# Optimization experiments

Measured on AMD Instinct MI355X. Metric: run time of the kernel, lower is better.

The kernel has to match this reference:

```python
import math
import jax
import jax.numpy as jnp
from jax import lax
import numpy as np

D_MODEL = 2048
BATCH = 4
SEQ = 2048
DEPTH = 2

GRID_W = 64
CTX_LEN = 256
HEAD_DIM = 128
HY_WIDTH = D_MODEL // 4
HY_SHORT = 3
HY_FILTER_HIDDEN = 64
HY_POS_BANDS = 16
HY_POS_EMB = 1 + 2 * HY_POS_BANDS
HY_DECAY_TARGET = 1e-2
HY_FAST_DECAY = 0.3
HY_SLOW_DECAY = 1.5
MLA_HEADS = (D_MODEL // 2) // HEAD_DIM
MLA_NOPE = HEAD_DIM
MLA_ROPE = 64
MLA_V = HEAD_DIM
Q_LORA = 3 * D_MODEL // 8
KV_LORA = D_MODEL // 4
MLA_BLOCK = 128
MLA_SCALE = (MLA_NOPE + MLA_ROPE) ** -0.5
NA_HEADS = (D_MODEL // 4) // HEAD_DIM
NA_KH = 8
NA_KW = 16
NA_QB = 16
NA_KB = 2 * NA_KW
NA_SCALE = HEAD_DIM ** -0.5
FFN_HIDDEN = ((8 * D_MODEL + 3 * 256 - 1) // (3 * 256)) * 256
ROPE_THETA = 10000.0
RMS_EPS = 1e-6
MASK_VALUE = -1e30
IN_SPLITS = (3 * HY_WIDTH, Q_LORA, KV_LORA, MLA_ROPE, 3 * NA_HEADS * HEAD_DIM)
IN_COLS = sum(IN_SPLITS)


def rmsnorm(x, g):
    xf = x.astype(jnp.float32)
    y = xf * lax.rsqrt(jnp.mean(xf * xf, axis=-1, keepdims=True) + RMS_EPS)
    return (y * g.astype(jnp.float32)).astype(x.dtype)


def modulate(x, g, shift, scale):
    return rmsnorm(x, g) * (1 + scale) + shift


def split_in(p):
    idx = [int(i) for i in np.cumsum(IN_SPLITS)[:-1]]
    return jnp.split(p, idx, axis=-1)


def axial_rope(n_tok):
    t = jnp.arange(n_tok)
    row = (t // GRID_W).astype(jnp.float32)
    col = (t % GRID_W).astype(jnp.float32)
    n_freq = MLA_ROPE // 4
    inv = ROPE_THETA ** (-jnp.arange(n_freq, dtype=jnp.float32) / n_freq)
    ang = jnp.concatenate([row[:, None] * inv, col[:, None] * inv], axis=-1)
    return jnp.cos(ang), jnp.sin(ang)


def apply_rope(x, cos, sin):
    half = x.shape[-1] // 2
    xf = x.astype(jnp.float32)
    x1, x2 = xf[..., :half], xf[..., half:]
    return jnp.concatenate([x1 * cos - x2 * sin, x2 * cos + x1 * sin], axis=-1).astype(x.dtype)


def short_conv(u, w, b):
    n = u.shape[1]
    up = jnp.pad(u, ((0, 0), (1, 1), (0, 0)))
    return up[:, :n] * w[0] + up[:, 1:n + 1] * w[1] + up[:, 2:] * w[2] + b


def hyena_filters(n, f_w1, f_b1, f_w2, f_b2, f_w3, f_freq):
    pos = jnp.arange(n, dtype=jnp.float32)
    t = jnp.linspace(0.0, 1.0, n, dtype=jnp.float32)
    bands = jnp.linspace(1e-4, HY_POS_BANDS - 1, HY_POS_BANDS, dtype=jnp.float32)
    ang = (2.0 * math.pi / n) * pos[:, None] * bands[None, :]
    z = jnp.concatenate([t[:, None], jnp.cos(ang), -jnp.sin(ang)], axis=-1)
    fr = f_freq.astype(jnp.float32)
    h = jnp.sin(fr * (z @ f_w1.astype(jnp.float32) + f_b1.astype(jnp.float32)))
    h = jnp.sin(fr * (h @ f_w2.astype(jnp.float32) + f_b2.astype(jnp.float32)))
    h = h @ f_w3.astype(jnp.float32)
    deltas = jnp.abs(jnp.linspace(math.log(HY_DECAY_TARGET) / HY_FAST_DECAY, math.log(HY_DECAY_TARGET) / HY_SLOW_DECAY, HY_WIDTH, dtype=jnp.float32))
    decay = jnp.exp(-t[:, None] * deltas[None, :])
    h = h.reshape(n, 2, HY_WIDTH) * decay[:, None, :]
    return h[:, 0], h[:, 1]


def hyena_mix(p, conv_w, conv_b, f_w1, f_b1, f_w2, f_b2, f_w3, f_freq, bias):
    n = p.shape[1]
    u = short_conv(p, conv_w, conv_b)
    v, x1, x2 = jnp.split(u, 3, axis=-1)
    h_fwd, h_bwd = hyena_filters(n, f_w1, f_b1, f_w2, f_b2, f_w3, f_freq)
    k_two = jnp.concatenate([h_fwd, jnp.zeros((1, HY_WIDTH), jnp.float32), h_bwd[:0:-1]], axis=0)
    zin = (x1 * v).astype(jnp.float32)
    y = jnp.fft.irfft(jnp.fft.rfft(zin, n=2 * n, axis=1) * jnp.fft.rfft(k_two, axis=0)[None], n=2 * n, axis=1)[:, :n]
    y = y + zin * bias.astype(jnp.float32)
    return (x2.astype(jnp.float32) * y).astype(p.dtype)


def mla_queries(cq, g_q, w_uq):
    b, n = cq.shape[0], cq.shape[1]
    q = (rmsnorm(cq, g_q) @ w_uq).reshape(b, n, MLA_HEADS, MLA_NOPE + MLA_ROPE)
    return q[..., :MLA_NOPE], q[..., MLA_NOPE:]


def mla_keys(ckv, g_kv, w_ukv):
    b, n = ckv.shape[0], ckv.shape[1]
    kv = (rmsnorm(ckv, g_kv) @ w_ukv).reshape(b, n, MLA_HEADS, MLA_NOPE + MLA_V)
    return kv[..., :MLA_NOPE], kv[..., MLA_NOPE:]


def mla_attend(qn, qr, kn, kr, v):
    s = jnp.einsum('bqhd,bkhd->bhqk', qn, kn) + jnp.einsum('bqhr,bkr->bhqk', qr, kr)
    p = jax.nn.softmax(s.astype(jnp.float32) * MLA_SCALE, axis=-1).astype(v.dtype)
    return jnp.einsum('bhqk,bkhd->bqhd', p, v)


def mla_latent(qn, qr, kn, kr, v):
    b, n = qn.shape[0], qn.shape[1]
    nb = n // MLA_BLOCK
    qn_b = jnp.moveaxis(qn.reshape(b, nb, MLA_BLOCK, MLA_HEADS, MLA_NOPE), 1, 0)
    qr_b = jnp.moveaxis(qr.reshape(b, nb, MLA_BLOCK, MLA_HEADS, MLA_ROPE), 1, 0)
    out = lax.map(lambda qq: mla_attend(qq[0], qq[1], kn, kr, v), (qn_b, qr_b))
    return jnp.moveaxis(out, 0, 1).reshape(b, n, MLA_HEADS * MLA_V)


def dense_attend(q, k, v, scale):
    s = jnp.einsum('bqhd,bkhd->bhqk', q, k).astype(jnp.float32) * scale
    p = jax.nn.softmax(s, axis=-1).astype(v.dtype)
    return jnp.einsum('bhqk,bkhd->bqhd', p, v)


def natten_latent(q, k, v, k_ctx, v_ctx, rpb):
    b, n_tok = q.shape[0], q.shape[1]
    rows = n_tok // GRID_W
    kh = min(NA_KH, rows)
    n_cb = GRID_W // NA_QB
    q_col = np.arange(GRID_W).reshape(n_cb, NA_QB)
    c_start = np.clip(q_col - NA_KW // 2, 0, GRID_W - NA_KW)
    k_col = np.clip(c_start[:, :1], 0, GRID_W - NA_KB) + np.arange(NA_KB)
    col_ok = (k_col[:, None, :] >= c_start[:, :, None]) & (k_col[:, None, :] < c_start[:, :, None] + NA_KW)
    col_idx = np.clip(k_col[:, None, :] - q_col[:, :, None] + NA_KW - 1, 0, 2 * NA_KW - 2)
    rpb_cols = rpb.astype(jnp.float32)[:, :, col_idx]
    qg = q.reshape(b, rows, GRID_W, NA_HEADS, HEAD_DIM)
    kg = k.reshape(b, rows, GRID_W, NA_HEADS, HEAD_DIM)
    vg = v.reshape(b, rows, GRID_W, NA_HEADS, HEAD_DIM)
    n_loc = kh * NA_KB

    def one_row(r):
        r0 = jnp.clip(r - kh // 2, 0, rows - kh)
        k_blk = lax.dynamic_slice_in_dim(kg, r0, kh, axis=1)[:, :, k_col]
        v_blk = lax.dynamic_slice_in_dim(vg, r0, kh, axis=1)[:, :, k_col]
        q_blk = lax.dynamic_index_in_dim(qg, r, axis=1, keepdims=False).reshape(b, n_cb, NA_QB, NA_HEADS, HEAD_DIM)
        s_loc = jnp.einsum('bnqhd,bknchd->bhnqkc', q_blk, k_blk).astype(jnp.float32) * NA_SCALE
        bias = jnp.take(rpb_cols, r0 + jnp.arange(kh) - r + NA_KH - 1, axis=1).transpose(0, 2, 3, 1, 4)
        s_loc = jnp.where(col_ok[:, :, None, :], s_loc + bias, MASK_VALUE)
        s_ctx = jnp.einsum('bnqhd,bchd->bhnqc', q_blk, k_ctx).astype(jnp.float32) * NA_SCALE
        s_all = jnp.concatenate([s_loc.reshape(s_loc.shape[:4] + (n_loc,)), s_ctx], axis=-1)
        p = jax.nn.softmax(s_all, axis=-1).astype(v.dtype)
        p_loc = p[..., :n_loc].reshape(s_loc.shape)
        o = jnp.einsum('bhnqkc,bknchd->bnqhd', p_loc, v_blk) + jnp.einsum('bhnqc,bchd->bnqhd', p[..., n_loc:], v_ctx)
        return o.reshape(b, GRID_W, NA_HEADS, HEAD_DIM)

    out = lax.map(one_row, jnp.arange(rows))
    return jnp.moveaxis(out, 0, 1).reshape(b, n_tok, NA_HEADS * HEAD_DIM)


def swiglu(h, w_gate, w_up, w_down):
    return (jax.nn.silu(h @ w_gate) * (h @ w_up)) @ w_down


def trunk_layer(x, ctx, c, c_ctx, w_ada, b_ada, g_attn_pre, g_attn_post, g_ffn_pre, g_ffn_post, w_in,
                hy_conv_w, hy_conv_b, hy_f_w1, hy_f_b1, hy_f_w2, hy_f_b2, hy_f_w3, hy_f_freq, hy_bias,
                mla_g_q, mla_w_uq, mla_g_kv, mla_w_ukv, na_rpb, w_out, w_ffn_gate, w_ffn_up, w_ffn_down, ctx_out):
    b, n = x.shape[0], x.shape[1]
    n_ctx = ctx.shape[1]
    mx = [m[:, None, :] for m in jnp.split(jax.nn.silu(c) @ w_ada + b_ada, 6, axis=-1)]
    mc = [m[None, None, :] for m in jnp.split(jax.nn.silu(c_ctx) @ w_ada + b_ada, 6, axis=-1)]

    hx, cqx, ckvx, krx, nax = split_in(modulate(x, g_attn_pre, mx[0], mx[1]) @ w_in)
    hc, cqc, ckvc, krc, nac = split_in(modulate(ctx, g_attn_pre, mc[0], mc[1]) @ w_in)

    cos, sin = axial_rope(n)
    qn_x, qr_x = mla_queries(cqx, mla_g_q, mla_w_uq)
    qr_x = apply_rope(qr_x, cos[:, None, :], sin[:, None, :])
    kn_x, v_x = mla_keys(ckvx, mla_g_kv, mla_w_ukv)
    kr_x = apply_rope(krx, cos, sin)
    kn_c, v_c = mla_keys(ckvc, mla_g_kv, mla_w_ukv)
    mla_x = mla_latent(qn_x, qr_x, jnp.concatenate([kn_x, kn_c], axis=1), jnp.concatenate([kr_x, krc], axis=1),
                       jnp.concatenate([v_x, v_c], axis=1))

    q_na, k_na, v_na = [t.reshape(b, n, NA_HEADS, HEAD_DIM) for t in jnp.split(nax, 3, axis=-1)]
    qc_na, kc_na, vc_na = [t.reshape(b, n_ctx, NA_HEADS, HEAD_DIM) for t in jnp.split(nac, 3, axis=-1)]
    na_x = natten_latent(q_na, k_na, v_na, kc_na, vc_na, na_rpb)

    hy_args = (hy_conv_w, hy_conv_b, hy_f_w1, hy_f_b1, hy_f_w2, hy_f_b2, hy_f_w3, hy_f_freq, hy_bias)
    hy_x = hyena_mix(hx, *hy_args)

    y = jnp.concatenate([hy_x, mla_x, na_x], axis=-1) @ w_out
    x_new = x + mx[2] * rmsnorm(y, g_attn_post)
    x_new = x_new + mx[5] * rmsnorm(swiglu(modulate(x_new, g_ffn_pre, mx[3], mx[4]), w_ffn_gate, w_ffn_up, w_ffn_down), g_ffn_post)

    if ctx_out:
        qn_c, qr_c = mla_queries(cqc, mla_g_q, mla_w_uq)
        mla_c = mla_attend(qn_c, qr_c, kn_c, krc, v_c).reshape(b, n_ctx, MLA_HEADS * MLA_V)
        na_c = dense_attend(qc_na, kc_na, vc_na, NA_SCALE).reshape(b, n_ctx, NA_HEADS * HEAD_DIM)
        hy_c = hyena_mix(hc, *hy_args)
        yc = jnp.concatenate([hy_c, mla_c, na_c], axis=-1) @ w_out
        ctx = ctx + mc[2] * rmsnorm(yc, g_attn_post)
        ctx = ctx + mc[5] * rmsnorm(swiglu(modulate(ctx, g_ffn_pre, mc[3], mc[4]), w_ffn_gate, w_ffn_up, w_ffn_down), g_ffn_post)
    return x_new, ctx


def setup_inputs(seed: int = 0) -> dict:
    key = jax.random.key(seed)
    ks = iter(jax.random.split(key, 32))
    D = D_MODEL
# ... rest of the reference not shown
```

## Files before the change

kernel.hip:

```cpp
#include <hip/hip_runtime.h>
#include <hip/hip_cooperative_groups.h>
#include <cstdio>
#include <cstdint>
namespace cg = cooperative_groups;

#define LAS __attribute__((address_space(3)))
typedef unsigned short bf16_t;
typedef short bf16x8 __attribute__((ext_vector_type(8)));
typedef short s16x4 __attribute__((ext_vector_type(4)));
typedef float f32x4 __attribute__((ext_vector_type(4)));
typedef float f32x2 __attribute__((ext_vector_type(2)));
typedef float f32x16 __attribute__((ext_vector_type(16)));
typedef unsigned u32x4 __attribute__((ext_vector_type(4)));
typedef unsigned u32x2 __attribute__((ext_vector_type(2)));

constexpr int DM = 2048, NBATCH = 4, SEQ = 2048, CTXL = 256, NLAT = NBATCH * SEQ, NCTX = NBATCH * CTXL, TOK = NLAT + NCTX;
constexpr int INC = 4416, HYW = 512, QLORA = 768, KVLORA = 512, FF = 5632, ADA = 6 * DM;
constexpr int PRW = 3072;
constexpr int PR_KR = 1280, PR_NAQ = 1344, PR_NAK = 1856, PR_NAV = 2368;
constexpr float RMS_EPS = 1e-6f;
constexpr float MLA_SCALE = 0.07216878364870322f;
constexpr float NA_SCALE = 0.08838834764831845f;

constexpr size_t MiB = 1u << 20;
constexpr size_t WL_STRIDE = 98 * MiB;
constexpr size_t W_INR = 0, W_INH = 12 * MiB, W_UQ = 18 * MiB, W_UKV = 21 * MiB, W_OUT = 23 * MiB, W_GU = 31 * MiB, W_DN = 75 * MiB;
constexpr size_t A_H = 196 * MiB, A_YC = 232 * MiB, A_YF = 268 * MiB, A_XR = 340 * MiB, A_PR = 412 * MiB, A_PT = 466 * MiB, A_Q = 493 * MiB, A_KV = 520 * MiB, A_ACT = 412 * MiB;
constexpr size_t S_MOD = 556 * MiB, S_ROPE = 557 * MiB, S_SSQ = 558 * MiB, S_SSQY = 559 * MiB, S_FILT = 561 * MiB, S_FILTC = 578 * MiB, WS_NEED = 580 * MiB;
constexpr int FLEN = 2 * SEQ + 64, FLENC = 2 * CTXL + 64;

constexpr int LDS_BYTES = 147456;
#ifndef PHMASK
#define PHMASK 0xFFFFFFFFu
#endif
#define PH(n) ((PHMASK >> (n)) & 1u)

__device__ __forceinline__ unsigned cvt_pk_bf16(float lo, float hi) { unsigned r; asm volatile("v_cvt_pk_bf16_f32 %0, %1, %2" : "=v"(r) : "v"(lo), "v"(hi)); return r; }
__device__ __forceinline__ bf16_t f2bf(float f) { return (bf16_t)(cvt_pk_bf16(f, 0.f) & 0xffffu); }
__device__ __forceinline__ float bf2f(bf16_t h) { return __uint_as_float(((unsigned)h) << 16); }
__device__ __forceinline__ float wave_sum(float v) {
#pragma unroll
    for (int o = 1; o < 64; o <<= 1) v += __shfl_xor(v, o);
    return v;
}

namespace pg8 {
constexpr int BM = 256, BK = 64, HALF = 128, HTB = HALF * BK * 2, STAGE_BYTES = 8 * HTB, NXCD = 8, WGM = 8;
__host__ __device__ __forceinline__ int lds_byte(int r, int c) { const int st = (r >> 4) * 2 + (c >> 5), rr = r & 15, cc = c & 31, ob = rr * 64 + cc * 2; return st * 1024 + (ob ^ (((ob >> 9) & 1) << 5)); }
__host__ __device__ __forceinline__ void stage_rc(int b, int& R, int& C) { const int st = b / 1024, sb = b % 1024, swz = sb ^ (((sb >> 9) & 1) << 5); R = (st >> 1) * 16 + swz / 64; C = (st & 1) * 32 + (swz % 64) / 2; }
__host__ __device__ __forceinline__ int perm32(int rho) { const int n = rho >> 4, i = rho & 15; return 8 * (i >> 2) + 4 * n + (i & 3); }

struct Unit { int pm, pn; };
struct Gemm { const bf16_t* A; const bf16_t* Bt; int M, N, K, lda; };

struct StaticOrder {
    int nM, nN, nwg, G, c;
    __host__ __device__ void init(int M, int N, int G_, int c_) { nM = M / BM; nN = N / BM; nwg = nM * nN; G = G_; c = c_; }
    __host__ __device__ bool next(int i, Unit& u) const {
        const long L = (long)i * G + c; if (L >= nwg) return false;
        int wgid = (int)L; { const int q = nwg / NXCD, r = nwg % NXCD, xcd = wgid % NXCD, off = wgid / NXCD; wgid = (xcd < r ? xcd * (q + 1) : r * (q + 1) + (xcd - r) * q) + off; }
        const int nig = WGM * nN, gid = wgid / nig, fm = gid * WGM, gsz = (nM - fm) < WGM ? (nM - fm) : WGM;
        u.pm = fm + ((wgid % nig) % gsz); u.pn = (wgid % nig) / gsz; return true;
    }
};

template <class Epi>
__device__ __forceinline__ void gemm_phase(LAS unsigned char* lds, const Gemm g, const StaticOrder& S, const Epi& E) {
    int tid = threadIdx.x; asm volatile("" : "+v"(tid));
    const int wid = __builtin_amdgcn_readfirstlane(tid >> 6), lane = tid & 63, wr = wid >> 2, wc = wid & 3, fr = lane & 15, fq = lane >> 4;
    const int K = g.K, nt = K / BK;
    unsigned voffA[2], voffB[2];
#pragma unroll
    for (int i = 0; i < 2; ++i) { int R, C; stage_rc(tid * 16 + i * 8192, R, C); const int Rb = Epi::PERM ? ((R & ~31) + perm32(R & 31)) : R;
        voffA[i] = (unsigned)(R * g.lda + C) * 2u; voffB[i] = (unsigned)(Rb * K + C) * 2u; }
    const size_t kstep = (size_t)(BK * 2);
    const size_t hstepA = (size_t)HALF * g.lda * 2, hstepB = (size_t)HALF * K * 2;
    const size_t tstepA = 2 * hstepA, tstepB = 2 * hstepB;
    const unsigned ldsw = (unsigned)wid * 1024u;
    const int aoff = lds_byte(wr * 64 + fr, fq * 8), boff = lds_byte(wc * 32 + fr, fq * 8);
#define PG8_SA(b, h) (((b) * 2 + (h)) * HTB)
#define PG8_SB(b, h) ((4 + (b) * 2 + (h)) * HTB)
// ... 275 lines not shown
    bf16x8 vs0, vs1, ks0, ks1, kr0;
#define TOKOF(j) ((j) < a.n1 ? a.base1 + 64 * (j) : a.base2 + 64 * ((j) - a.n1))
#define SLOAD(j) do { const int t0_ = TOKOF(j); \
    vs0 = *(const bf16x8*)(a.V + (size_t)(t0_ + sr) * a.ldv + sc); vs1 = *(const bf16x8*)(a.V + (size_t)(t0_ + 32 + sr) * a.ldv + sc); \
    ks0 = *(const bf16x8*)(a.Kn + (size_t)(t0_ + sr) * a.ldk + sc); ks1 = *(const bf16x8*)(a.Kn + (size_t)(t0_ + 32 + sr) * a.ldk + sc); \
    if (DQK == 192) kr0 = *(const bf16x8*)(a.Kr + (size_t)(t0_ + krr) * a.ldkr + krc); } while (0)
#define SWRITE(b) do { *(bf16x8*)(V_lds + (b) * SHM_V + vst0) = vs0; *(bf16x8*)(V_lds + (b) * SHM_V + vst1) = vs1; \
    *(bf16x8*)(K_lds + (b) * SHM_K + KSWZ(sr, sc * 2)) = ks0; *(bf16x8*)(K_lds + (b) * SHM_K + KSWZ(32 + sr, sc * 2)) = ks1; \
    if (DQK == 192) *(bf16x8*)(K_lds + (b) * SHM_K + KSWZ(krr, 256 + krc * 2)) = kr0; } while (0)
#define QKT(P0, P1, b) do { P0 = f32x16{}; P1 = f32x16{}; const char* Ks_ = K_lds + (b) * SHM_K; \
    _Pragma("unroll") for (int d0 = 0; d0 < ND; ++d0) { const int cb = (d0 * 16 + hi * 8) * 2; \
      const bf16x8 b0_ = *(const bf16x8*)(Ks_ + KSWZ(r32, cb)); const bf16x8 b1_ = *(const bf16x8*)(Ks_ + KSWZ(32 + r32, cb)); \
      P0 = __builtin_amdgcn_mfma_f32_32x32x16_bf16(b0_, qr[d0], P0, 0, 0, 0); P1 = __builtin_amdgcn_mfma_f32_32x32x16_bf16(b1_, qr[d0], P1, 0, 0, 0); } } while (0)
#define MASK(P0, P1, j) do { if (NA && (j) >= a.n1) { const int rr_ = a.rlo + (j) - a.n1; const bool rowok_ = (rr_ >= r0w) && (rr_ < r0w + 8); \
      const int drow_ = min(max(rr_ - qr_row + 7, 0), 14) * 32; \
      _Pragma("unroll") for (int i = 0; i < 16; ++i) { const int kc_ = crow(i, hi); \
        { const bool ok_ = rowok_ && (kc_ >= csw) && (kc_ < csw + 16); const float bv_ = bt[drow_ + min(max(kc_ - qc + 15, 0), 30)]; P0[i] = ok_ ? P0[i] + bv_ : -INFINITY; } \
        { const int k2_ = kc_ + 32; const bool ok_ = rowok_ && (k2_ >= csw) && (k2_ < csw + 16); const float bv_ = bt[drow_ + min(max(k2_ - qc + 15, 0), 30)]; P1[i] = ok_ ? P1[i] + bv_ : -INFINITY; } } } } while (0)
#define RESC(al) do { if (__any((al) < 1.f)) { if (hi == 0) al_l[r32] = (al); asm volatile("s_waitcnt lgkmcnt(0)" ::: "memory"); \
    _Pragma("unroll") for (int d = 0; d < 4; ++d) _Pragma("unroll") for (int r = 0; r < 16; ++r) o[d][r] *= al_l[crow(r, hi)]; } } while (0)
    f32x16 p0, p1; float al; bf16x8 pa0, pa1, pa2, pa3; const int NT = a.nt;
    SLOAD(0); SWRITE(0); __syncthreads();
    for (int j = 0; j < NT; ++j) {
        const int cb_ = j & 1;
        if (j + 1 < NT) SLOAD(j + 1);
        SBAR(); QKT(p0, p1, cb_); MASK(p0, p1, j);
        partialSM(p0, p1, m_reg, al, C, thr);
        RESC(al);
        finishSM(p0, p1, al, l_reg, pa0, pa1, pa2, pa3); SBAR();
        pv_d0(o, vb0 + cb_ * SHM_V, pa0, pa1, pa2, pa3);
        if (j + 1 < NT) SWRITE(cb_ ^ 1);
        __syncthreads();
    }
    if (hi == 0) li_l[r32] = l_reg; asm volatile("s_waitcnt lgkmcnt(0)" ::: "memory");
    float rli[16];
#pragma unroll
    for (int r = 0; r < 16; ++r) rli[r] = __builtin_amdgcn_rcpf(li_l[crow(r, hi)]);
    bf16_t* Ow = a.O + (size_t)(wid * QBLK) * a.ldo;
#pragma unroll
    for (int r = 0; r < 16; ++r) { const int orow = crow(r, hi);
#pragma unroll
        for (int d0 = 0; d0 < 4; ++d0) Ow[(size_t)orow * a.ldo + d0 * 32 + r32] = f2bf(o[d0][r] * rli[r]); }
#undef KSWZ
#undef TOKOF
#undef SLOAD
#undef SWRITE
#undef QKT
#undef MASK
#undef RESC
}
#undef SBAR
}

struct Params { const float* in[29]; float* out; unsigned char* ws; };
enum { I_X = 0, I_C, I_CTX, I_CCTX, I_WADA, I_BADA, I_GAPRE, I_GAPOST, I_GFPRE, I_GFPOST, I_WIN, I_HCW, I_HCB, I_FW1, I_FB1, I_FW2, I_FB2, I_FW3, I_FFREQ, I_HBIAS,
       I_GQ, I_WUQ, I_GKV, I_WUKV, I_RPB, I_WOUT, I_WG, I_WU, I_WD };

__device__ __forceinline__ const float* INP(int i) { int j = i; asm volatile("" : "+s"(j)); return ((const float* const __attribute__((address_space(4)))*)__builtin_amdgcn_kernarg_segment_ptr())[j]; }
template <class Map>
__device__ __forceinline__ void transpose_item(const float* W, int K, int N, bf16_t* WT, const float* kscale, LAS float* scr, int item, int lane, const Map& map) {
    const int nblk = N / 32, kb = item / nblk, nb = item % nblk, k0 = 64 * kb, n0 = 32 * nb;
#pragma unroll 8
    for (int i = 0; i < 32; ++i) { const int kk = 2 * i + (lane >> 5); float v = W[(size_t)(k0 + kk) * N + n0 + (lane & 31)]; if (kscale) v *= kscale[k0 + kk]; scr[kk * 33 + (lane & 31)] = v; }
    asm volatile("s_waitcnt lgkmcnt(0)" ::: "memory");
    const int c = lane & 7;
#pragma unroll
    for (int j = 0; j < 4; ++j) { const int n = (lane >> 3) + 8 * j; const LAS float* s = scr + (8 * c) * 33 + n;
        u32x4 o; o.x = cvt_pk_bf16(s[0 * 33], s[1 * 33]); o.y = cvt_pk_bf16(s[2 * 33], s[3 * 33]); o.z = cvt_pk_bf16(s[4 * 33], s[5 * 33]); o.w = cvt_pk_bf16(s[6 * 33], s[7 * 33]);
        const int drow = map(n0 + n);
        if (drow >= 0) *(u32x4*)(WT + (size_t)drow * K + k0 + 8 * c) = o; }
    asm volatile("s_waitcnt lgkmcnt(0)" ::: "memory");
}
struct MapIdent { __device__ int operator()(int n) const { return n; } };
struct MapInH   { __device__ int operator()(int n) const { return n < 1536 ? n : -1; } };
struct MapInR   { __device__ int operator()(int n) const { if (n < 1536) return -1; const int r = n - 1536; if (r >= PR_KR && r < PR_KR + 64) { const int i = r - PR_KR; return PR_KR + (i < 32 ? 2 * i : 2 * (i - 32) + 1); } return r; } };
struct MapUQ    { __device__ int operator()(int n) const { const int h = n / 192, j = n % 192; if (j < 128) return n; const int i = j - 128; return h * 192 + 128 + (i < 32 ? 2 * i : 2 * (i - 32) + 1); } };
struct MapGate  { __device__ int operator()(int n) const { return 256 * (n >> 7) + (n & 127); } };
struct MapUp    { __device__ int operator()(int n) const { return 256 * (n >> 7) + 128 + (n & 127); } };

__global__ void __launch_bounds__(512, 2) fwd_mega(Params p) {
    extern __shared__ __attribute__((aligned(16))) unsigned char lds[];
    cg::grid_group grid = cg::this_grid();
    LAS unsigned char* ldsl = (LAS unsigned char*)lds;
    const int wave = __builtin_amdgcn_readfirstlane(threadIdx.x >> 6);
    const int G = gridDim.x, bx = blockIdx.x;
    const int vcu = (G % 8 == 0) ? (bx % 8) * (G / 8) + bx / 8 : bx;
    const int gw = vcu * 8 + wave, NGW = G * 8;
#define DECL_PTRS(L) unsigned char* ws = (unsigned char*)INP(30); asm volatile("" : "+s"(ws)); int tid = threadIdx.x; asm volatile("" : "+v"(tid)); const int lane = tid & 63; (void)lane; \
    float* MOD = (float*)(ws + S_MOD); float* ROPE = (float*)(ws + S_ROPE); float* SSQ = (float*)(ws + S_SSQ); float* SSQY = (float*)(ws + S_SSQY); \
    bf16_t* FILT = (bf16_t*)(ws + S_FILT); bf16_t* FILTC = (bf16_t*)(ws + S_FILTC); \
    bf16_t* Hb = (bf16_t*)(ws + A_H); bf16_t* YC = (bf16_t*)(ws + A_YC); float* YF = (float*)(ws + A_YF); float* XR = (float*)(ws + A_XR); \
    bf16_t* PR = (bf16_t*)(ws + A_PR); bf16_t* PT = (bf16_t*)(ws + A_PT); bf16_t* Qb = (bf16_t*)(ws + A_Q); bf16_t* KVb = (bf16_t*)(ws + A_KV); bf16_t* ACT = (bf16_t*)(ws + A_ACT); \
    unsigned char* wl = ws + (size_t)(L) * WL_STRIDE; const float* mod = MOD + (size_t)(L) * 5 * ADA; \
    (void)ROPE; (void)SSQ; (void)SSQY; (void)FILT; (void)FILTC; (void)Hb; (void)YC; (void)YF; (void)XR; (void)PR; (void)PT; (void)Qb; (void)KVb; (void)ACT; (void)wl; (void)mod;

    {
        DECL_PTRS(0)
        if (PH(14)) {
        LAS float* sS = (LAS float*)ldsl;
        LAS float* red = (LAS float*)(ldsl + 5 * 2048 * 4);
        for (int i = tid; i < 5 * DM; i += 512) { const int m = i / DM, k = i % DM; const float v = (m < 4) ? INP(I_C)[m * DM + k] : INP(I_CCTX)[k]; sS[i] = v / (1.0f + __expf(-v)); }
        __syncthreads();
        for (int item = vcu; item < 2 * (ADA / 32); item += G) {
            const int l = item / (ADA / 32), n0 = (item % (ADA / 32)) * 32;
            const float* W = INP(I_WADA) + (size_t)l * DM * ADA + n0 + (lane & 31);
            float acc[5] = {0.f, 0.f, 0.f, 0.f, 0.f};
            const int kbase = wave * 256 + (lane >> 5);
#pragma unroll 16
            for (int kk = 0; kk < 128; ++kk) { const int k = kbase + 2 * kk; const float w = W[(size_t)k * ADA];
#pragma unroll
                for (int m = 0; m < 5; ++m) acc[m] += sS[m * DM + k] * w; }
#pragma unroll
            for (int m = 0; m < 5; ++m) { acc[m] += __shfl_xor(acc[m], 32); if (lane < 32) red[(wave * 5 + m) * 32 + lane] = acc[m]; }
            __syncthreads();
            if (tid < 160) { const int m = tid >> 5, c = tid & 31; float s = 0.f;
#pragma unroll
                for (int w = 0; w < 8; ++w) s += red[(w * 5 + m) * 32 + c];
                MOD[((size_t)l * 5 + m) * ADA + n0 + c] = s + INP(I_BADA)[(size_t)l * ADA + n0 + c]; }
            __syncthreads();
        }
        }
        for (int i = bx * 512 + tid; i < SEQ * 32; i += G * 512) { const int t = i >> 5, f = i & 31; const float pos = (f < 16) ? (float)(t >> 6) : (float)(t & 63);
            const float inv = powf(10000.0f, -(float)(f & 15) / 16.0f); const float ang = pos * inv; ROPE[2 * i] = cosf(ang); ROPE[2 * i + 1] = sinf(ang); }
        for (int l = 0; l < 2; ++l) { u32x4* z = (u32x4*)(ws + l * WL_STRIDE + W_INR + (size_t)2880 * DM * 2); const int n16 = 192 * DM * 2 / 16;
            for (int i = bx * 512 + tid; i < n16; i += G * 512) z[i] = (u32x4){0u, 0u, 0u, 0u}; }
        for (int i = bx * 512 + tid; i < 2 * HYW * 2 * 128; i += G * 512) {
            const int s = i & 127, cd = i >> 7, d = (cd & 1) * 4; bf16_t* f = FILT + (size_t)cd * FLEN;
            if (s < 64) { if (s <= d + 32) f[s] = 0; } else { const int ii = FLEN - 128 + s; if (ii >= d + 2 * SEQ + 32) f[ii] = 0; } }
        for (int i = bx * 512 + tid; i < HYW * 2 * 128; i += G * 512) {
            const int s = i & 127, cd = i >> 7, d = (cd & 1) * 4; bf16_t* f = FILTC + (size_t)cd * FLENC;
            if (s < 64) { if (s <= d + 32) f[s] = 0; } else { const int ii = FLENC - 128 + s; if (ii >= d + 2 * CTXL + 32) f[ii] = 0; } }
        __syncthreads();
        if (PH(15))
        {
            LAS float* hb = (LAS float*)(ldsl + wave * 16384);
            constexpr int ITEMS_LAT = (SEQ / 64) * 16, ITEMS_CTX = (CTXL / 64) * 16, NIT = 2 * ITEMS_LAT + ITEMS_CTX;
            for (int it = gw; it < NIT; it += NGW) {
                int set, r; if (it < ITEMS_LAT) { set = 0; r = it; } else if (it < 2 * ITEMS_LAT) { set = 1; r = it - ITEMS_LAT; } else { set = 2; r = it - 2 * ITEMS_LAT; }
                const int l = (set == 1) ? 1 : 0, n = (set == 2) ? CTXL : SEQ, pos = (r >> 4) * 64 + lane, c0 = (r & 15) * 64;
                const float* w1 = INP(I_FW1) + l * 33 * 64; const float* b1 = INP(I_FB1) + l * 64; const float* w2 = INP(I_FW2) + l * 64 * 64; const float* b2 = INP(I_FB2) + l * 64;
                const float* w3 = INP(I_FW3) + (size_t)l * 64 * 1024; const float* fr = INP(I_FFREQ) + l * 64;
                const float tt = (float)pos / (float)(n - 1);
                constexpr float INV2PI = 0.15915494309189535f;
                hb[lane] = tt;
#pragma unroll
                for (int i = 0; i < 16; ++i) { const float band = 1e-4f + (float)i * ((15.0f - 1e-4f) / 15.0f); const float rev = (float)pos * band / (float)n;
                    hb[(1 + i) * 64 + lane] = __builtin_amdgcn_cosf(rev); hb[(17 + i) * 64 + lane] = -__builtin_amdgcn_sinf(rev); }
                float h1[64];
#pragma unroll
                for (int j = 0; j < 64; ++j) h1[j] = b1[j];
                for (int i = 0; i < 33; ++i) { const float zi = hb[i * 64 + lane];
#pragma unroll
                    for (int j = 0; j < 64; ++j) h1[j] += zi * w1[i * 64 + j]; }
#pragma unroll
                for (int j = 0; j < 64; ++j) hb[j * 64 + lane] = __builtin_amdgcn_sinf(fr[j] * h1[j] * INV2PI);
#pragma unroll
                for (int j = 0; j < 64; ++j) h1[j] = b2[j];
                for (int i = 0; i < 64; ++i) { const float zi = hb[i * 64 + lane];
#pragma unroll
                    for (int j = 0; j < 64; ++j) h1[j] += zi * w2[i * 64 + j]; }
#pragma unroll
                for (int j = 0; j < 64; ++j) hb[j * 64 + lane] = __builtin_amdgcn_sinf(fr[j] * h1[j] * INV2PI);
#pragma unroll
                for (int j = 0; j < 64; ++j) h1[j] = 0.f;
                for (int i = 0; i < 64; ++i) { const float zi = hb[i * 64 + lane];
#pragma unroll
                    for (int j = 0; j < 64; ++j) h1[j] += zi * w3[i * 1024 + c0 + j]; }
                const bool bwd = c0 >= HYW; const int cb = bwd ? c0 - HYW : c0;
                bf16_t* F = (set == 2) ? FILTC : FILT + (size_t)l * HYW * 2 * FLEN; const int flen = (set == 2) ? FLENC : FLEN;
#pragma unroll
                for (int j = 0; j < 64; ++j) { const int c = cb + j;
                    const float delta = fabsf(-15.350567286626973f + (float)c * ((-3.0701134573253945f + 15.350567286626973f) / 511.0f));
                    const float kv = h1[j] * __expf(-tt * delta); const bf16_t kb = f2bf(kv);
                    bf16_t* f0 = F + (size_t)(c * 2) * flen;
                    if (!bwd) { f0[n + 32 - pos] = kb; f0[flen + 4 + n + 32 - pos] = kb; }
                    else if (pos >= 1) { f0[n + 32 + pos] = kb; f0[flen + 4 + n + 32 + pos] = kb; } }
            }
        }
        __syncthreads();
        if (PH(16))
        {
            LAS float* scr = (LAS float*)(ldsl + wave * 16384);
            constexpr int I_IN = 32 * (INC / 32), I_UQ = (QLORA / 64) * (1536 / 32), I_UKV = (KVLORA / 64) * (2048 / 32), I_OUT = 32 * 64, I_G = 32 * (FF / 32), I_D = (FF / 64) * 64;
            constexpr int PER_L = I_IN + I_UQ + I_UKV + I_OUT + 2 * I_G + I_D;
            for (int it = gw; it < 2 * PER_L; it += NGW) {
                const int l = it / PER_L; int r = it % PER_L; unsigned char* wl = ws + (size_t)l * WL_STRIDE;
                if (r < I_IN) { const int nb = r % (INC / 32); const float* W = INP(I_WIN) + (size_t)l * DM * INC;
                    if (nb < 48) transpose_item(W, DM, INC, (bf16_t*)(wl + W_INH), nullptr, scr, r, lane, MapInH()); else transpose_item(W, DM, INC, (bf16_t*)(wl + W_INR), nullptr, scr, r, lane, MapInR()); continue; } r -= I_IN;
                if (r < I_UQ) { transpose_item(INP(I_WUQ) + (size_t)l * QLORA * 1536, QLORA, 1536, (bf16_t*)(wl + W_UQ), INP(I_GQ) + l * QLORA, scr, r, lane, MapUQ()); continue; } r -= I_UQ;
                if (r < I_UKV) { transpose_item(INP(I_WUKV) + (size_t)l * KVLORA * 2048, KVLORA, 2048, (bf16_t*)(wl + W_UKV), INP(I_GKV) + l * KVLORA, scr, r, lane, MapIdent()); continue; } r -= I_UKV;
                if (r < I_OUT) { transpose_item(INP(I_WOUT) + (size_t)l * DM * DM, DM, DM, (bf16_t*)(wl + W_OUT), nullptr, scr, r, lane, MapIdent()); continue; } r -= I_OUT;
                if (r < I_G) { transpose_item(INP(I_WG) + (size_t)l * DM * FF, DM, FF, (bf16_t*)(wl + W_GU), nullptr, scr, r, lane, MapGate()); continue; } r -= I_G;
                if (r < I_G) { transpose_item(INP(I_WU) + (size_t)l * DM * FF, DM, FF, (bf16_t*)(wl + W_GU), nullptr, scr, r, lane, MapUp()); continue; } r -= I_G;
                transpose_item(INP(I_WD) + (size_t)l * FF * DM, FF, DM, (bf16_t*)(wl + W_DN), nullptr, scr, r, lane, MapIdent());
            }
        }
    }
    grid.sync();

    for (int l = 0; l < 2; ++l) {
        const int MR = (l == 0) ? TOK : NLAT;
        if (l == 0) {
            if (PH(1)) {
            DECL_PTRS(l)
            const float* gpre = INP(I_GAPRE);
            for (int row = gw; row < TOK; row += NGW) {
                const float* src = (row < NLAT) ? INP(I_X) + (size_t)row * DM : INP(I_CTX) + (size_t)(row - NLAT) * DM;
                const int bm = (row < NLAT) ? (row >> 11) : 4; const float* mrow = mod + (size_t)bm * ADA;
                f32x4 v[8]; float ss = 0.f;
#pragma unroll
                for (int j = 0; j < 8; ++j) { v[j] = *(const f32x4*)(src + 4 * lane + 256 * j); ss += pg8::dot4(v[j]); }
                const float rs = 1.0f / sqrtf(wave_sum(ss) * (1.0f / DM) + RMS_EPS);
#pragma unroll
                for (int j = 0; j < 8; ++j) { const int k = 4 * lane + 256 * j; const f32x4 gg = *(const f32x4*)(gpre + k), sh = *(const f32x4*)(mrow + k), sc = *(const f32x4*)(mrow + DM + k);
                    const f32x4 hh = v[j] * rs * gg * (sc + 1.0f) + sh; u32x2 w; w.x = cvt_pk_bf16(hh[0], hh[1]); w.y = cvt_pk_bf16(hh[2], hh[3]); *(u32x2*)(Hb + (size_t)row * DM + k) = w; }
            }
            }
            grid.sync();
        }
        if (PH(2)) {
            DECL_PTRS(l)
            { pg8::Gemm g{Hb, (const bf16_t*)(wl + W_INR), TOK, PRW, DM, DM}; pg8::StaticOrder S; S.init(TOK, PRW, G, bx); pg8::EpiPR E{PR, SSQ, ROPE}; pg8::gemm_phase(ldsl, g, S, E); }
            { pg8::Gemm g{(const bf16_t*)(wl + W_INH), Hb, 1536, TOK, DM, DM}; pg8::StaticOrder S; S.init(1536, TOK, G, (bx + 176) % G); pg8::EpiBf16 E{PT, TOK}; pg8::gemm_phase(ldsl, g, S, E); }
        }
        grid.sync();
        if (PH(3)) {
            DECL_PTRS(l)
            const int MQ = (l == 0) ? TOK : NLAT;
            { pg8::Gemm g{PR, (const bf16_t*)(wl + W_UQ), MQ, 1536, QLORA, PRW}; pg8::StaticOrder S; S.init(MQ, 1536, G, bx); pg8::EpiQ E{Qb, SSQ, ROPE}; pg8::gemm_phase(ldsl, g, S, E); }
            { pg8::Gemm g{PR + QLORA, (const bf16_t*)(wl + W_UKV), TOK, 2048, KVLORA, PRW}; pg8::StaticOrder S; S.init(TOK, 2048, G, (bx + 40) % G); pg8::EpiKV E{KVb, SSQ}; pg8::gemm_phase(ldsl, g, S, E); }
        }
        grid.sync();
        {
            DECL_PTRS(l)
            char* al = (char*)lds;
            if (PH(10))
            for (int uidx = vcu; uidx < 256; uidx += G) {
                const int bh = uidx >> 3, qb = uidx & 7, b = bh >> 3, h = bh & 7; const int row0 = b * SEQ + qb * 256;
                att::Args a; a.Q = Qb + (size_t)row0 * 1536 + h * 192; a.ldq = 1536; a.Kn = KVb + h * 256; a.ldk = 2048; a.Kr = PR + PR_KR; a.ldkr = PRW; a.V = KVb + h * 256 + 128; a.ldv = 2048;
                a.O = YC + (size_t)row0 * DM + 512 + h * 128; a.ldo = DM; a.nt = 36; a.n1 = 32; a.base1 = b * SEQ; a.base2 = NLAT + b * CTXL; a.scale = MLA_SCALE; a.g = 0; a.rlo = 0; a.bias = nullptr;
                att::unit<192, false>(a, al);
            }
            const float* rpb = INP(I_RPB) + (size_t)l * 4 * 15 * 31;
            if (PH(11))
            for (int uidx = vcu; uidx < 128; uidx += G) {
                const int bh = uidx >> 3, gq = uidx & 7, b = bh >> 2, h = bh & 3; const int row0 = b * SEQ + gq * 256;
                const int rlo = min(max(4 * gq - 4, 0), 24), nr = (gq == 0 || gq == 7) ? 8 : 12;
                att::Args a; a.Q = PR + (size_t)row0 * PRW + PR_NAQ + h * 128; a.ldq = PRW; a.Kn = PR + PR_NAK + h * 128; a.ldk = PRW; a.Kr = nullptr; a.ldkr = 0; a.V = PR + PR_NAV + h * 128; a.ldv = PRW;
                a.O = YC + (size_t)row0 * DM + 1536 + h * 128; a.ldo = DM; a.nt = 4 + nr; a.n1 = 4; a.base1 = NLAT + b * CTXL; a.base2 = b * SEQ + rlo * 64; a.scale = NA_SCALE; a.g = gq; a.rlo = rlo; a.bias = rpb + h * 15 * 31;
                att::unit<128, true>(a, al);
            }
            if (l == 0 && PH(12)) {
                for (int uidx = vcu; uidx < 32; uidx += G) { const int b = uidx >> 3, h = uidx & 7; const int row0 = NLAT + b * CTXL;
                    att::Args a; a.Q = Qb + (size_t)row0 * 1536 + h * 192; a.ldq = 1536; a.Kn = KVb + h * 256; a.ldk = 2048; a.Kr = PR + PR_KR; a.ldkr = PRW; a.V = KVb + h * 256 + 128; a.ldv = 2048;
                    a.O = YC + (size_t)row0 * DM + 512 + h * 128; a.ldo = DM; a.nt = 4; a.n1 = 4; a.base1 = row0; a.base2 = row0; a.scale = MLA_SCALE; a.g = 0; a.rlo = 0; a.bias = nullptr;
                    att::unit<192, false>(a, al); }
                for (int uidx = vcu; uidx < 16; uidx += G) { const int b = uidx >> 2, h = uidx & 3; const int row0 = NLAT + b * CTXL;
                    att::Args a; a.Q = PR + (size_t)row0 * PRW + PR_NAQ + h * 128; a.ldq = PRW; a.Kn = PR + PR_NAK + h * 128; a.ldk = PRW; a.Kr = nullptr; a.ldkr = 0; a.V = PR + PR_NAV + h * 128; a.ldv = PRW;
                    a.O = YC + (size_t)row0 * DM + 1536 + h * 128; a.ldo = DM; a.nt = 4; a.n1 = 4; a.base1 = row0; a.base2 = row0; a.scale = NA_SCALE; a.g = 0; a.rlo = 0; a.bias = nullptr;
                    att::unit<128, false>(a, al); }
            }
            if (PH(13)) {
                const float* cw = INP(I_HCW) + (size_t)l * 3 * 1536; const float* cb = INP(I_HCB) + (size_t)l * 1536; const float* hbias = INP(I_HBIAS) + (size_t)l * HYW;
                const int nunits = (l == 0) ? 2 * HYW : HYW;
                for (int uidx = (vcu + 128) % G; uidx < nunits; uidx += G) {
                    const int set = uidx >= HYW ? 1 : 0, c = uidx - set * HYW, n = set ? CTXL : SEQ, col0 = set ? NLAT : 0, LZ = n + 40, flen = set ? FLENC : FLEN;
                    const bf16_t* filt = set ? FILTC + (size_t)c * 2 * FLENC : FILT + ((size_t)l * HYW + c) * 2 * FLEN;
                    bf16_t* ZS = (bf16_t*)lds;
                    bf16_t* RF = ZS + 16 * LZ;
                    bf16_t* X2S = RF + 2 * flen;
                    __syncthreads();
                    for (int i = tid; i < (16 * LZ) / 8; i += 512) ((u32x4*)ZS)[i] = (u32x4){0u, 0u, 0u, 0u};
                    for (int i = tid; i < (2 * flen) / 8; i += 512) ((u32x4*)RF)[i] = ((const u32x4*)filt)[i];
                    __syncthreads();
                    const float wv0 = cw[c], wv1 = cw[1536 + c], wv2 = cw[3072 + c], bv = cb[c];
                    const float wa0 = cw[HYW + c], wa1 = cw[1536 + HYW + c], wa2 = cw[3072 + HYW + c], ba = cb[HYW + c];
                    const float wx0 = cw[2 * HYW + c], wx1 = cw[1536 + 2 * HYW + c], wx2 = cw[3072 + 2 * HYW + c], bx2 = cb[2 * HYW + c];
                    const bf16_t* pv_ = PT + (size_t)c * TOK + col0; const bf16_t* pa_ = PT + (size_t)(HYW + c) * TOK + col0; const bf16_t* px_ = PT + (size_t)(2 * HYW + c) * TOK + col0;
                    for (int i = tid; i < n; i += 512) {
                        const int b = i / (n / 4), s0 = (i % (n / 4)) * 4; const size_t off = (size_t)b * n + s0;
                        float v[6], x1[6], x2[6];
                        { const u32x2 w = *(const u32x2*)(pv_ + off); v[1] = bf2f(w.x & 0xffff); v[2] = bf2f(w.x >> 16); v[3] = bf2f(w.y & 0xffff); v[4] = bf2f(w.y >> 16);
                          v[0] = s0 > 0 ? bf2f(pv_[off - 1]) : 0.f; v[5] = s0 + 4 < n ? bf2f(pv_[off + 4]) : 0.f; }
                        { const u32x2 w = *(const u32x2*)(pa_ + off); x1[1] = bf2f(w.x & 0xffff); x1[2] = bf2f(w.x >> 16); x1[3] = bf2f(w.y & 0xffff); x1[4] = bf2f(w.y >> 16);
                          x1[0] = s0 > 0 ? bf2f(pa_[off - 1]) : 0.f; x1[5] = s0 + 4 < n ? bf2f(pa_[off + 4]) : 0.f; }
                        { const u32x2 w = *(const u32x2*)(px_ + off); x2[1] = bf2f(w.x & 0xffff); x2[2] = bf2f(w.x >> 16); x2[3] = bf2f(w.y & 0xffff); x2[4] = bf2f(w.y >> 16);
                          x2[0] = s0 > 0 ? bf2f(px_[off - 1]) : 0.f; x2[5] = s0 + 4 < n ? bf2f(px_[off + 4]) : 0.f; }
#pragma unroll
                        for (int e = 0; e < 4; ++e) {
                            const float uv = wv0 * v[e] + wv1 * v[e + 1] + wv2 * v[e + 2] + bv, ua = wa0 * x1[e] + wa1 * x1[e + 1] + wa2 * x1[e + 2] + ba, ux = wx0 * x2[e] + wx1 * x2[e + 1] + wx2 * x2[e + 2] + bx2;
                            const bf16_t zb = f2bf(ua * uv); const int s = s0 + e;
#pragma unroll
                            for (int sg = 0; sg < 4; ++sg) ZS[(sg * 4 + b) * LZ + s + 32 - sg] = zb;
                            X2S[b * n + s] = f2bf(ux);
                        }
                    }
                    __syncthreads();
                    const int NT0 = n / 128, TPW = NT0 >= 8 ? NT0 / 8 : 1, nks = (n + 32) / 32;
                    if (wave * TPW < NT0) {
                        const int rho = lane & 15, gq4 = lane >> 4, colb = (lane & 15) >> 2, sg = lane & 3;
                        const bf16_t* zrow = ZS + (sg * 4 + colb) * LZ + 8 * gq4;
                        f32x4 acc[2][2] = {{{0.f, 0.f, 0.f, 0.f}, {0.f, 0.f, 0.f, 0.f}}, {{0.f, 0.f, 0.f, 0.f}, {0.f, 0.f, 0.f, 0.f}}};
                        const int T0a = 128 * (wave * TPW);
                        const bf16_t* ra = RF + (n - T0a - 8 * rho + 8 * gq4);
                        for (int ks = 0; ks < nks; ++ks) {
                            const bf16x8 bfr = *(const bf16x8*)(zrow + 32 * ks);
                            const bf16x8 a00 = *(const bf16x8*)(ra + 32 * ks), a01 = *(const bf16x8*)(ra + flen + 32 * ks);
                            acc[0][0] = __builtin_amdgcn_mfma_f32_16x16x32_bf16(a00, bfr, acc[0][0], 0, 0, 0);
                            acc[0][1] = __builtin_amdgcn_mfma_f32_16x16x32_bf16(a01, bfr, acc[0][1], 0, 0, 0);
                            if (TPW == 2) {
                                const bf16x8 a10 = *(const bf16x8*)(ra - 128 + 32 * ks), a11 = *(const bf16x8*)(ra - 128 + flen + 32 * ks);
                                acc[1][0] = __builtin_amdgcn_mfma_f32_16x16x32_bf16(a10, bfr, acc[1][0], 0, 0, 0);
                                acc[1][1] = __builtin_amdgcn_mfma_f32_16x16x32_bf16(a11, bfr, acc[1][1], 0, 0, 0);
                            }
                        }
                        const float hb_ = hbias[c];
#pragma unroll
                        for (int ti = 0; ti < 2; ++ti) { if (ti < TPW) {
#pragma unroll
                            for (int di = 0; di < 2; ++di)
#pragma unroll
                                for (int rg = 0; rg < 4; ++rg) { const int t = T0a + 128 * ti + 8 * (4 * gq4 + rg) + 4 * di + sg;
                                    const float zt = bf2f(ZS[colb * LZ + t + 32]), x2v = bf2f(X2S[colb * n + t]);
                                    YC[(size_t)(col0 + colb * n + t) * DM + c] = f2bf(x2v * (acc[ti][di][rg] + zt * hb_)); } } }
                    }
                }
            }
        }
        grid.sync();
        if (PH(5)) { DECL_PTRS(l) pg8::Gemm g{YC, (const bf16_t*)(wl + W_OUT), MR, DM, DM, DM}; pg8::StaticOrder S; S.init(MR, DM, G, bx); pg8::EpiF32S E{YF, SSQY}; pg8::gemm_phase(ldsl, g, S, E); }
        grid.sync();
        if (PH(6)) {
            DECL_PTRS(l)
            const float* gpost = INP(I_GAPOST) + l * DM; const float* gfpre = INP(I_GFPRE) + l * DM;
            for (int row = gw; row < MR; row += NGW) {
                const float* xs = (l == 0) ? ((row < NLAT) ? INP(I_X) + (size_t)row * DM : INP(I_CTX) + (size_t)(row - NLAT) * DM) : XR + (size_t)row * DM;
                const int bm = (row < NLAT) ? (row >> 11) : 4; const float* mrow = mod + (size_t)bm * ADA;
                float sy = (lane < 32) ? SSQY[(size_t)row * 32 + lane] : 0.f; sy = wave_sum(sy);
                const float rsy = 1.0f / sqrtf(sy * (1.0f / DM) + RMS_EPS);
                f32x4 v[8]; float ss = 0.f;
#pragma unroll
                for (int j = 0; j < 8; ++j) { const int k = 4 * lane + 256 * j; const f32x4 xv = *(const f32x4*)(xs + k), yv = *(const f32x4*)(YF + (size_t)row * DM + k), gg = *(const f32x4*)(gpost + k), gt = *(const f32x4*)(mrow + 2 * DM + k);
                    v[j] = xv + gt * (yv * rsy * gg); ss += pg8::dot4(v[j]); *(f32x4*)(XR + (size_t)row * DM + k) = v[j]; }
                const float rs = 1.0f / sqrtf(wave_sum(ss) * (1.0f / DM) + RMS_EPS);
#pragma unroll
                for (int j = 0; j < 8; ++j) { const int k = 4 * lane + 256 * j; const f32x4 gg = *(const f32x4*)(gfpre + k), sh = *(const f32x4*)(mrow + 3 * DM + k), sc = *(const f32x4*)(mrow + 4 * DM + k);
                    const f32x4 hh = v[j] * rs * gg * (sc + 1.0f) + sh; u32x2 w; w.x = cvt_pk_bf16(hh[0], hh[1]); w.y = cvt_pk_bf16(hh[2], hh[3]); *(u32x2*)(Hb + (size_t)row * DM + k) = w; }
            }
        }
        grid.sync();
        if (PH(7)) { DECL_PTRS(l) pg8::Gemm g{Hb, (const bf16_t*)(wl + W_GU), MR, 2 * FF, DM, DM}; pg8::StaticOrder S; S.init(MR, 2 * FF, G, bx); pg8::EpiSwiGLU E{ACT}; pg8::gemm_phase(ldsl, g, S, E); }
        grid.sync();
        if (PH(8)) { DECL_PTRS(l) pg8::Gemm g{ACT, (const bf16_t*)(wl + W_DN), MR, DM, FF, FF}; pg8::StaticOrder S; S.init(MR, DM, G, bx); pg8::EpiF32S E{YF, SSQY}; pg8::gemm_phase(ldsl, g, S, E); }
        grid.sync();
        if (PH(9)) {
            DECL_PTRS(l)
            const float* gpost = INP(I_GFPOST) + l * DM; const float* gnext = INP(I_GAPRE) + DM; const float* modn = MOD + (size_t)5 * ADA;
            for (int row = gw; row < MR; row += NGW) {
                const int bm = (row < NLAT) ? (row >> 11) : 4; const float* mrow = mod + (size_t)bm * ADA; const float* mnext = modn + (size_t)bm * ADA;
                float sy = (lane < 32) ? SSQY[(size_t)row * 32 + lane] : 0.f; sy = wave_sum(sy);
                const float rsy = 1.0f / sqrtf(sy * (1.0f / DM) + RMS_EPS);
                f32x4 v[8]; float ss = 0.f;
                float* dst = (l == 0) ? XR + (size_t)row * DM : (float*)INP(29) + (size_t)row * DM;
#pragma unroll
                for (int j = 0; j < 8; ++j) { const int k = 4 * lane + 256 * j; const f32x4 xv = *(const f32x4*)(XR + (size_t)row * DM + k), yv = *(const f32x4*)(YF + (size_t)row * DM + k), gg = *(const f32x4*)(gpost + k), gt = *(const f32x4*)(mrow + 5 * DM + k);
                    v[j] = xv + gt * (yv * rsy * gg); ss += pg8::dot4(v[j]); *(f32x4*)(dst + k) = v[j]; }
                if (l == 0) {
                    const float rs = 1.0f / sqrtf(wave_sum(ss) * (1.0f / DM) + RMS_EPS);
#pragma unroll
                    for (int j = 0; j < 8; ++j) { const int k = 4 * lane + 256 * j; const f32x4 gg = *(const f32x4*)(gnext + k), sh = *(const f32x4*)(mnext + k), sc = *(const f32x4*)(mnext + DM + k);
                        const f32x4 hh = v[j] * rs * gg * (sc + 1.0f) + sh; u32x2 w; w.x = cvt_pk_bf16(hh[0], hh[1]); w.y = cvt_pk_bf16(hh[2], hh[3]); *(u32x2*)(Hb + (size_t)row * DM + k) = w; }
                }
            }
        }
        if (l == 0) grid.sync();
    }
}

extern "C" void kernel_launch(void* const* d_in, const int* in_sizes, int n_in, void* d_out, int out_size, void* d_ws, size_t ws_size, hipStream_t stream) {
    static int grid = 0;
    if (grid == 0) {
        if (n_in != 29 || out_size != NLAT * DM || ws_size < WS_NEED) { fprintf(stderr, "kernel_launch: unexpected shapes: n_in %d out %d ws %zu\n", n_in, out_size, ws_size); grid = -1; return; }
        int dev = 0, cus = 0, per_cu = 0;
        (void)hipGetDevice(&dev); (void)hipDeviceGetAttribute(&cus, hipDeviceAttributeMultiprocessorCount, dev);
        (void)hipFuncSetAttribute((const void*)fwd_mega, hipFuncAttributeMaxDynamicSharedMemorySize, LDS_BYTES);
        (void)hipOccupancyMaxActiveBlocksPerMultiprocessor(&per_cu, (const void*)fwd_mega, 512, LDS_BYTES);
        if (per_cu < 1) { fprintf(stderr, "kernel_launch: occupancy query reports %d blocks per CU\n", per_cu); }
        grid = cus;
    }
    if (grid < 0) return;
    Params p{};
    for (int i = 0; i < 29; ++i) p.in[i] = (const float*)d_in[i];
    p.out = (float*)d_out; p.ws = (unsigned char*)d_ws;
    void* args[] = {&p};
    hipError_t e = hipLaunchCooperativeKernel((const void*)fwd_mega, dim3(grid), dim3(512), args, LDS_BYTES, stream);
    if (e != hipSuccess) fprintf(stderr, "cooperative launch failed: %s (grid %d)\n", hipGetErrorString(e), grid);
}
```

Baseline: 3.029 ms.

## Replace cooperative grid.sync with hierarchical per-XCD atomic barrier

Swaps the cooperative-groups grid barriers between phases of the persistent megakernel for a custom two-level barrier. Blocks first arrive on a counter for their own XCD, then one block per XCD arrives on a top-level counter, and the release travels back through per-XCD generation words. The aim is to cut cross-die atomic traffic and the latency of each grid-wide sync. In exchange it brings in hand-written memory fences, spin loops with sleep, and a timeout escape that could break correctness if it ever fires.

```diff
diff --git a/kernel.hip b/kernel.hip
--- a/kernel.hip
+++ b/kernel.hip
@@ -26,7 +26,7 @@
 constexpr size_t WL_STRIDE = 98 * MiB;
 constexpr size_t W_INR = 0, W_INH = 12 * MiB, W_UQ = 18 * MiB, W_UKV = 21 * MiB, W_OUT = 23 * MiB, W_GU = 31 * MiB, W_DN = 75 * MiB;
 constexpr size_t A_H = 196 * MiB, A_YC = 232 * MiB, A_YF = 268 * MiB, A_XR = 340 * MiB, A_PR = 412 * MiB, A_PT = 466 * MiB, A_Q = 493 * MiB, A_KV = 520 * MiB, A_ACT = 412 * MiB;
-constexpr size_t S_MOD = 556 * MiB, S_ROPE = 557 * MiB, S_SSQ = 558 * MiB, S_SSQY = 559 * MiB, S_FILT = 561 * MiB, S_FILTC = 578 * MiB, WS_NEED = 580 * MiB;
+constexpr size_t S_MOD = 556 * MiB, S_ROPE = 557 * MiB, S_SSQ = 558 * MiB, S_SSQY = 559 * MiB, S_FILT = 561 * MiB, S_FILTC = 578 * MiB, S_CTL = 580 * MiB, WS_NEED = 581 * MiB;
 constexpr int FLEN = 2 * SEQ + 64, FLENC = 2 * CTXL + 64;
 
 constexpr int LDS_BYTES = 147456;
@@ -408,6 +408,67 @@
 #undef SBAR
 }
 
+#define XB_TMO      128
+#define XB_XCNT(j)  (256  + 64 * (j))
+#define XB_XSUB(j)  (1280 + 64 * (j))
+#define XB_XGEN(j)  (2304 + 64 * (j))
+#define XB_TOP      3328
+#define XB_TOPGEN   3392
+#define XCD_BAR_WORDS 3456
+#define XB_SPIN_CAP (1u << 18)
+__device__ __forceinline__ unsigned xb_ld(unsigned* p)              { return __hip_atomic_load(p, __ATOMIC_RELAXED, __HIP_MEMORY_SCOPE_AGENT); }
+__device__ __forceinline__ unsigned xb_add(unsigned* p, unsigned v) { return __hip_atomic_fetch_add(p, v, __ATOMIC_RELAXED, __HIP_MEMORY_SCOPE_AGENT); }
+__device__ __forceinline__ unsigned xb_xcc_id() { return (unsigned)__builtin_amdgcn_s_getreg((3 << 11) | 20) & 0xFu; }
+#define XB_SPIN(cond, bar) do { unsigned _sp = 0; while (cond) { __builtin_amdgcn_s_sleep(1); \
+    if ((++_sp & 255u) == 0u) { if (xb_ld(&(bar)[XB_TMO])) break; if (_sp > XB_SPIN_CAP) { atomicAdd(&(bar)[XB_TMO], 1u); break; } } } } while (0)
+struct XcdBarrier { unsigned* bar; unsigned x; volatile LAS unsigned* st; };
+__device__ __forceinline__ XcdBarrier xcd_barrier_post(unsigned* bar, volatile LAS unsigned* st) {
+    XcdBarrier b; b.bar = bar; b.x = xb_xcc_id(); b.st = st;
+    if (threadIdx.x == 0) (void)xb_add(&bar[XB_XCNT(b.x)], 1u);
+    return b;
+}
+__device__ __forceinline__ void xcd_barrier_complete(unsigned* bar, unsigned x, unsigned& nloc, unsigned& nx) {
+    const unsigned G = gridDim.x * gridDim.y * gridDim.z;
+    unsigned sum, cnt, mine, sp = 0u;
+    for (;;) {
+        sum = 0u; cnt = 0u; mine = 0u;
+#pragma unroll
+        for (unsigned j = 0; j < 16; ++j) { const unsigned c = xb_ld(&bar[XB_XCNT(j)]); sum += c; cnt += (c > 0u) ? 1u : 0u; mine = (j == x) ? c : mine; }
+        if (sum == G) break;
+        __builtin_amdgcn_s_sleep(1);
+        if ((++sp & 255u) == 0u) { if (xb_ld(&bar[XB_TMO])) break; if (sp > XB_SPIN_CAP) { atomicAdd(&bar[XB_TMO], 1u); break; } }
+    }
+    nloc = mine > 0u ? mine : 1u; nx = cnt > 0u ? cnt : 1u;
+}
+__device__ __forceinline__ void xcd_barrier(const XcdBarrier& b) {
+    asm volatile("s_waitcnt vmcnt(0)" ::: "memory");
+    __syncthreads();
+    if (threadIdx.x == 0) {
+        unsigned* bar = b.bar;
+        __builtin_amdgcn_s_waitcnt(0);
+        unsigned nloc = b.st[0], nx = b.st[1];
+        if (nloc == 0u) { xcd_barrier_complete(bar, b.x, nloc, nx); b.st[0] = nloc; b.st[1] = nx; }
+        const unsigned old = xb_add(&bar[XB_XSUB(b.x)], 1u);
+        const unsigned gen = old / nloc;
+        if (old + 1u == (gen + 1u) * nloc) {
+            __builtin_amdgcn_fence(__ATOMIC_RELEASE, "agent");
+            asm volatile("s_waitcnt vmcnt(0)" ::: "memory");
+            const unsigned og = xb_add(&bar[XB_TOP], 1u);
+            const unsigned tg = og / nx;
+            if (og + 1u == (tg + 1u) * nx) xb_add(&bar[XB_TOPGEN], 1u);
+            else XB_SPIN(xb_ld(&bar[XB_TOPGEN]) == tg, bar);
+            __builtin_amdgcn_fence(__ATOMIC_ACQUIRE, "agent");
+            xb_add(&bar[XB_XGEN(b.x)], 1u);
+            asm volatile("s_waitcnt vmcnt(0)" ::: "memory");
+        } else {
+            XB_SPIN(xb_ld(&bar[XB_XGEN(b.x)]) == gen, bar);
+            __builtin_amdgcn_fence(__ATOMIC_ACQUIRE, "agent");
+            asm volatile("s_waitcnt vmcnt(0)" ::: "memory");
+        }
+    }
+    __syncthreads();
+}
+
 struct Params { const float* in[29]; float* out; unsigned char* ws; };
 enum { I_X = 0, I_C, I_CTX, I_CCTX, I_WADA, I_BADA, I_GAPRE, I_GAPOST, I_GFPRE, I_GFPOST, I_WIN, I_HCW, I_HCB, I_FW1, I_FB1, I_FW2, I_FB2, I_FW3, I_FFREQ, I_HBIAS,
        I_GQ, I_WUQ, I_GKV, I_WUKV, I_RPB, I_WOUT, I_WG, I_WU, I_WD };
@@ -450,8 +511,11 @@
     unsigned char* wl = ws + (size_t)(L) * WL_STRIDE; const float* mod = MOD + (size_t)(L) * 5 * ADA; \
     (void)ROPE; (void)SSQ; (void)SSQY; (void)FILT; (void)FILTC; (void)Hb; (void)YC; (void)YF; (void)XR; (void)PR; (void)PT; (void)Qb; (void)KVb; (void)ACT; (void)wl; (void)mod;
 
+    volatile LAS unsigned* MISC = (volatile LAS unsigned*)(ldsl + 131072);
+    if (threadIdx.x == 0) { MISC[0] = 0u; MISC[1] = 0u; }
     {
         DECL_PTRS(0)
+        if (bx == 0) { unsigned* bz = (unsigned*)(ws + S_CTL); for (int i = tid; i < XCD_BAR_WORDS; i += 512) bz[i] = 0u; }
         if (PH(14)) {
         LAS float* sS = (LAS float*)ldsl;
         LAS float* red = (LAS float*)(ldsl + 5 * 2048 * 4);
@@ -553,6 +617,7 @@
         }
     }
     grid.sync();
+    XcdBarrier xb = xcd_barrier_post((unsigned*)((unsigned char*)INP(30) + S_CTL), MISC);
 
     for (int l = 0; l < 2; ++l) {
         const int MR = (l == 0) ? TOK : NLAT;
@@ -572,21 +637,21 @@
                     const f32x4 hh = v[j] * rs * gg * (sc + 1.0f) + sh; u32x2 w; w.x = cvt_pk_bf16(hh[0], hh[1]); w.y = cvt_pk_bf16(hh[2], hh[3]); *(u32x2*)(Hb + (size_t)row * DM + k) = w; }
             }
             }
-            grid.sync();
+            xcd_barrier(xb);
         }
         if (PH(2)) {
             DECL_PTRS(l)
             { pg8::Gemm g{Hb, (const bf16_t*)(wl + W_INR), TOK, PRW, DM, DM}; pg8::StaticOrder S; S.init(TOK, PRW, G, bx); pg8::EpiPR E{PR, SSQ, ROPE}; pg8::gemm_phase(ldsl, g, S, E); }
             { pg8::Gemm g{(const bf16_t*)(wl + W_INH), Hb, 1536, TOK, DM, DM}; pg8::StaticOrder S; S.init(1536, TOK, G, (bx + 176) % G); pg8::EpiBf16 E{PT, TOK}; pg8::gemm_phase(ldsl, g, S, E); }
         }
-        grid.sync();
+        xcd_barrier(xb);
         if (PH(3)) {
             DECL_PTRS(l)
             const int MQ = (l == 0) ? TOK : NLAT;
             { pg8::Gemm g{PR, (const bf16_t*)(wl + W_UQ), MQ, 1536, QLORA, PRW}; pg8::StaticOrder S; S.init(MQ, 1536, G, bx); pg8::EpiQ E{Qb, SSQ, ROPE}; pg8::gemm_phase(ldsl, g, S, E); }
             { pg8::Gemm g{PR + QLORA, (const bf16_t*)(wl + W_UKV), TOK, 2048, KVLORA, PRW}; pg8::StaticOrder S; S.init(TOK, 2048, G, (bx + 40) % G); pg8::EpiKV E{KVb, SSQ}; pg8::gemm_phase(ldsl, g, S, E); }
         }
-        grid.sync();
+        xcd_barrier(xb);
         {
             DECL_PTRS(l)
             char* al = (char*)lds;
@@ -683,9 +748,9 @@
                 }
             }
         }
-        grid.sync();
+        xcd_barrier(xb);
         if (PH(5)) { DECL_PTRS(l) pg8::Gemm g{YC, (const bf16_t*)(wl + W_OUT), MR, DM, DM, DM}; pg8::StaticOrder S; S.init(MR, DM, G, bx); pg8::EpiF32S E{YF, SSQY}; pg8::gemm_phase(ldsl, g, S, E); }
-        grid.sync();
+        xcd_barrier(xb);
         if (PH(6)) {
             DECL_PTRS(l)
             const float* gpost = INP(I_GAPOST) + l * DM; const float* gfpre = INP(I_GFPRE) + l * DM;
@@ -704,11 +769,11 @@
                     const f32x4 hh = v[j] * rs * gg * (sc + 1.0f) + sh; u32x2 w; w.x = cvt_pk_bf16(hh[0], hh[1]); w.y = cvt_pk_bf16(hh[2], hh[3]); *(u32x2*)(Hb + (size_t)row * DM + k) = w; }
             }
         }
-        grid.sync();
+        xcd_barrier(xb);
         if (PH(7)) { DECL_PTRS(l) pg8::Gemm g{Hb, (const bf16_t*)(wl + W_GU), MR, 2 * FF, DM, DM}; pg8::StaticOrder S; S.init(MR, 2 * FF, G, bx); pg8::EpiSwiGLU E{ACT}; pg8::gemm_phase(ldsl, g, S, E); }
-        grid.sync();
+        xcd_barrier(xb);
         if (PH(8)) { DECL_PTRS(l) pg8::Gemm g{ACT, (const bf16_t*)(wl + W_DN), MR, DM, FF, FF}; pg8::StaticOrder S; S.init(MR, DM, G, bx); pg8::EpiF32S E{YF, SSQY}; pg8::gemm_phase(ldsl, g, S, E); }
-        grid.sync();
+        xcd_barrier(xb);
         if (PH(9)) {
             DECL_PTRS(l)
             const float* gpost = INP(I_GFPOST) + l * DM; const float* gnext = INP(I_GAPRE) + DM; const float* modn = MOD + (size_t)5 * ADA;
@@ -729,7 +794,7 @@
                 }
             }
         }
-        if (l == 0) grid.sync();
+        if (l == 0) xcd_barrier(xb);
     }
 }
 
```

New measurement: 2.688 ms. 1.13x faster.
